# Optimization experiments

Hardware: AMD Instinct MI355X
Metric: run time of the kernel (lower is better)

## Reference

```python
"""Hybrid decoder block: parallel short gated convolution and differential attention branches.

One layer (DEPTH=1) of a pre-norm residual trunk:
  h      = RMSNorm(x)
  P      = h @ W_in   (single combined projection, columns partitioned into
           [conv branch: x_a, C, B, z_a | diff-attn branch: q, k, v, z_b | merge gates g_a, g_b])
  y_a    = W_out_a( silu(z_a) * B * causal_dwconv3( C * x_a ) )
  y_b    = W_out_b( silu(z_b) * DiffAttn(q, k, v) )
  out    = W_o( sigmoid(g_a) * y_a + sigmoid(g_b) * y_b )
  x      = x + out
final: RMSNorm(x).

Inputs:  x (BATCH, SEQ, D_MODEL) float32 plus per-layer stacked weights (leading DEPTH axis).
Output:  (BATCH, SEQ, D_MODEL).
"""
import math
import jax, jax.numpy as jnp
from jax import lax

D_MODEL = 1024
BATCH = 16
SEQ = 4096
DEPTH = 1

CONV_WIDTH = D_MODEL
CONV_K = 3
DA_HEADS = 8
DA_HEAD_DIM = 64
DA_VALUE_DIM = 2 * DA_HEAD_DIM
DA_WIDTH = DA_HEADS * DA_VALUE_DIM
Q_BLOCK = 128
COLS_CONV = 4 * CONV_WIDTH
COLS_ATTN = 3 * DA_WIDTH + DA_WIDTH
COLS_GATE = 2 * D_MODEL
IN_COLS = COLS_CONV + COLS_ATTN + COLS_GATE
NORM_EPS = 1e-6
HEAD_NORM_EPS = 1e-5


def rms_norm(x, w, eps):
    xf = x.astype(jnp.float32)
    y = xf * lax.rsqrt(jnp.mean(xf * xf, axis=-1, keepdims=True) + eps)
    return (y * w.astype(jnp.float32)).astype(x.dtype)


def lambda_init(layer_idx):
    return 0.8 - 0.6 * math.exp(-0.3 * layer_idx)


def causal_short_conv(u, w):
    """Depthwise causal conv over positions. u: (B, S, C), w: (K, C); y_t = sum_j w_j u_{t-K+1+j}."""
    k = w.shape[0]
    s = u.shape[1]
    up = jnp.pad(u, ((0, 0), (k - 1, 0), (0, 0)))
    y = up[:, 0:s] * w[0]
    for j in range(1, k):
        y = y + up[:, j:j + s] * w[j]
    return y


def short_conv_branch(xa, c, b, z, conv_w, w_out):
    u = causal_short_conv(c * xa, conv_w)
    return (jax.nn.silu(z) * b * u) @ w_out


def diff_attention(q, k, v, lam):
    """q, k: (B, S, H, 2, d); v: (B, S, H, 2d); lam scalar. Causal, NoPE.
    Returns (B, S, H, 2d) = (softmax(q1 k1^T) - lam softmax(q2 k2^T)) v per head."""
    s_len = q.shape[1]
    scale = DA_HEAD_DIM ** -0.5
    qh = jnp.transpose(q, (0, 2, 3, 1, 4))
    kh = jnp.transpose(k, (0, 2, 3, 1, 4))
    vh = jnp.transpose(v, (0, 2, 1, 3))
    outs = []
    for i in range(s_len // Q_BLOCK):
        lo, hi = i * Q_BLOCK, (i + 1) * Q_BLOCK
        qb = qh[:, :, :, lo:hi]
        kb = kh[:, :, :, :hi]
        vb = vh[:, :, :hi]
        sc = jnp.einsum('bhcqd,bhckd->bhcqk', qb, kb).astype(jnp.float32) * scale
        mask = jnp.arange(hi)[None, :] <= jnp.arange(lo, hi)[:, None]
        sc = jnp.where(mask, sc, -jnp.inf)
        p = jax.nn.softmax(sc, axis=-1)
        attn = p[:, :, 0] - lam * p[:, :, 1]
        outs.append(jnp.einsum('bhqk,bhkd->bhqd', attn.astype(v.dtype), vb))
    o = jnp.concatenate(outs, axis=2)
    return jnp.transpose(o, (0, 2, 1, 3))


def diff_attention_branch(q, k, v, z, lq1, lk1, lq2, lk2, head_norm_w, w_out, layer_idx):
    bsz, s_len = q.shape[0], q.shape[1]
    lam_init = lambda_init(layer_idx)
    lam = (jnp.exp(jnp.sum(lq1.astype(jnp.float32) * lk1.astype(jnp.float32)))
           - jnp.exp(jnp.sum(lq2.astype(jnp.float32) * lk2.astype(jnp.float32)))
           + lam_init)
    q = q.reshape(bsz, s_len, DA_HEADS, 2, DA_HEAD_DIM)
    k = k.reshape(bsz, s_len, DA_HEADS, 2, DA_HEAD_DIM)
    v = v.reshape(bsz, s_len, DA_HEADS, DA_VALUE_DIM)
    o = diff_attention(q, k, v, lam)
    o = rms_norm(o, head_norm_w, HEAD_NORM_EPS) * (1.0 - lam_init)
    o = o.reshape(bsz, s_len, DA_WIDTH)
    return (jax.nn.silu(z) * o) @ w_out


def setup_inputs(seed: int = 0) -> dict:
    key = jax.random.key(seed)
    ks = jax.random.split(key, 16)
    f32 = jnp.float32
    x = jax.random.normal(ks[0], (BATCH, SEQ, D_MODEL), f32)
    norm_w = 1.0 + 0.02 * jax.random.normal(ks[1], (DEPTH, D_MODEL), f32)
    w_in = jax.random.normal(ks[2], (DEPTH, D_MODEL, IN_COLS), f32) * D_MODEL ** -0.5
    conv_w = jax.random.normal(ks[3], (DEPTH, CONV_K, CONV_WIDTH), f32) * CONV_K ** -0.5
    w_out_a = jax.random.normal(ks[4], (DEPTH, CONV_WIDTH, D_MODEL), f32) * CONV_WIDTH ** -0.5
    lambda_q1 = 0.1 * jax.random.normal(ks[5], (DEPTH, DA_HEAD_DIM), f32)
    lambda_k1 = 0.1 * jax.random.normal(ks[6], (DEPTH, DA_HEAD_DIM), f32)
    lambda_q2 = 0.1 * jax.random.normal(ks[7], (DEPTH, DA_HEAD_DIM), f32)
    lambda_k2 = 0.1 * jax.random.normal(ks[8], (DEPTH, DA_HEAD_DIM), f32)
    head_norm_w = 1.0 + 0.02 * jax.random.normal(ks[9], (DEPTH, DA_VALUE_DIM), f32)
    w_out_b = jax.random.normal(ks[10], (DEPTH, DA_WIDTH, D_MODEL), f32) * DA_WIDTH ** -0.5
    b_gate = 0.02 * jax.random.normal(ks[11], (DEPTH, COLS_GATE), f32)
    w_o = jax.random.normal(ks[12], (DEPTH, D_MODEL, D_MODEL), f32) * D_MODEL ** -0.5
    final_norm_w = 1.0 + 0.02 * jax.random.normal(ks[13], (D_MODEL,), f32)
    return {"x": x, "norm_w": norm_w, "w_in": w_in, "conv_w": conv_w, "w_out_a": w_out_a,
            "lambda_q1": lambda_q1, "lambda_k1": lambda_k1, "lambda_q2": lambda_q2,
            "lambda_k2": lambda_k2, "head_norm_w": head_norm_w, "w_out_b": w_out_b,
            "b_gate": b_gate, "w_o": w_o, "final_norm_w": final_norm_w}


def reference(x, norm_w, w_in, conv_w, w_out_a, lambda_q1, lambda_k1, lambda_q2, lambda_k2,
              head_norm_w, w_out_b, b_gate, w_o, final_norm_w):
    c0 = 0
    c1 = c0 + COLS_CONV
    c2 = c1 + COLS_ATTN
    for layer in range(DEPTH):
        h = rms_norm(x, norm_w[layer], NORM_EPS)
        proj = h @ w_in[layer]
        xa, cg, bg, za = jnp.split(proj[..., c0:c1], 4, axis=-1)
        q, k, v, zb = jnp.split(proj[..., c1:c2], 4, axis=-1)
        gates = jax.nn.sigmoid(proj[..., c2:] + b_gate[layer])
        g_a, g_b = jnp.split(gates, 2, axis=-1)
        y_a = short_conv_branch(xa, cg, bg, za, conv_w[layer], w_out_a[layer])
        y_b = diff_attention_branch(q, k, v, zb, lambda_q1[layer], lambda_k1[layer],
                                    lambda_q2[layer], lambda_k2[layer], head_norm_w[layer],
                                    w_out_b[layer], layer)
        x = x + (g_a * y_a + g_b * y_b) @ w_o[layer]
    return rms_norm(x, final_norm_w, NORM_EPS)
```

## Files before the change

### kernel.hip

```cpp
#include <hip/hip_runtime.h>
#include <cstdio>
#include <cstdint>
#include <hip/hip_cooperative_groups.h>
namespace pg8 {
#define PG8_LAS __attribute__((address_space(3)))
typedef unsigned short bf16_t;
typedef short bf16x8 __attribute__((ext_vector_type(8)));
typedef float f32x4 __attribute__((ext_vector_type(4)));
typedef unsigned u32x4 __attribute__((ext_vector_type(4)));
constexpr int BM = 256, BK = 64, HALF = 128, HTB = HALF * BK * 2  , STAGE_BYTES = 8 * HTB, NXCD = 8, WGM = 8;

__host__ __device__ __forceinline__ int lds_byte(int r, int c) { const int st = (r >> 4) * 2 + (c >> 5), rr = r & 15, cc = c & 31, ob = rr * 64 + cc * 2; return st * 1024 + (ob ^ (((ob >> 9) & 1) << 5)); }
__host__ __device__ __forceinline__ void stage_rc(int b, int& R, int& C) { const int st = b / 1024, sb = b % 1024, swz = sb ^ (((sb >> 9) & 1) << 5); R = (st >> 1) * 16 + swz / 64; C = (st & 1) * 32 + (swz % 64) / 2; }
__host__ __device__ __forceinline__ int perm32(int rho) { const int n = rho >> 4, i = rho & 15; return 8 * (i >> 2) + 4 * n + (i & 3); }

struct Unit { int pm, pn; };
struct Gemm { const bf16_t* A; const bf16_t* Bt; int M, N, K; };

struct StaticOrder {
    int nM, nN, nwg, G, c;
    __host__ __device__ void init(int M, int N, int G_, int c_) { nM = M / BM; nN = N / BM; nwg = nM * nN; G = G_; c = c_; }
    __host__ __device__ bool next(int i, Unit& u) const {
        const long L = (long)i * G + c; if (L >= nwg) return false;
        int wgid = (int)L; { const int q = nwg / NXCD, r = nwg % NXCD, xcd = wgid % NXCD, off = wgid / NXCD; wgid = (xcd < r ? xcd * (q + 1) : r * (q + 1) + (xcd - r) * q) + off; }
        const int nig = WGM * nN, gid = wgid / nig, fm = gid * WGM, gsz = (nM - fm) < WGM ? (nM - fm) : WGM;
        u.pm = fm + ((wgid % nig) % gsz); u.pn = (wgid % nig) / gsz; return true;
    }
    __device__ __forceinline__ void a_ready(const Unit&) const {}
    __device__ __forceinline__ void done(const Unit&) const {}
};

typedef float cvt_f32x2_t __attribute__((ext_vector_type(2))); typedef __bf16 cvt_bf16x2_t __attribute__((ext_vector_type(2)));
__device__ __forceinline__ unsigned cvt_pk_bf16(float lo, float hi) { cvt_f32x2_t v = {lo, hi}; cvt_bf16x2_t b = __builtin_convertvector(v, cvt_bf16x2_t); return __builtin_bit_cast(unsigned, b); }
typedef float f32x2 __attribute__((ext_vector_type(2)));
__device__ __forceinline__ float sigmoid_f(float x) { return __builtin_amdgcn_rcpf(1.0f + __builtin_amdgcn_exp2f(-1.4426950408889634f * x)); }
__device__ __forceinline__ float silu_f(float x) { return x * sigmoid_f(x); }
__device__ __forceinline__ float bf_lo(unsigned w) { return __builtin_bit_cast(float, w << 16); }
__device__ __forceinline__ float bf_hi(unsigned w) { return __builtin_bit_cast(float, w & 0xffff0000u); }
typedef unsigned u32x2 __attribute__((ext_vector_type(2)));

struct EpiInProj {
    static constexpr bool PERM = true, AFTER_DRAIN = false;
    bf16_t* CX; bf16_t* SB; bf16_t* QKVZ; size_t stride; bf16_t* GT; const float* bgate; float qscale;
    __device__ __forceinline__ void operator()(const f32x4 (&acc)[2][2][4][2], const Unit& u, int wr, int wc, int fr, int fq) const {
        const int row0 = u.pm * BM + wr * 64 + fr;
        if (u.pn < 16) {
            const int ch = u.pn * 64 + wc * 16 + fq * 4;
#pragma unroll
            for (int ai = 0; ai < 2; ++ai)
#pragma unroll
                for (int m = 0; m < 4; ++m) {
                    const size_t off = (size_t)(row0 + ai * HALF + m * 16) * 1024 + ch;
                    const f32x4 xa = acc[ai][0][m][0], cg = acc[ai][0][m][1], bg = acc[ai][1][m][0], za = acc[ai][1][m][1];
                    const f32x4 cx = xa * cg;
                    f32x4 sb; sb[0] = silu_f(za[0]) * bg[0]; sb[1] = silu_f(za[1]) * bg[1]; sb[2] = silu_f(za[2]) * bg[2]; sb[3] = silu_f(za[3]) * bg[3];
                    u32x2 w0, w1; w0.x = cvt_pk_bf16(cx[0], cx[1]); w0.y = cvt_pk_bf16(cx[2], cx[3]); w1.x = cvt_pk_bf16(sb[0], sb[1]); w1.y = cvt_pk_bf16(sb[2], sb[3]);
                    *(u32x2*)(CX + off) = w0; *(u32x2*)(SB + off) = w1;
                }
        } else if (u.pn < 32) {
            const int t = (u.pn - 16) >> 2; bf16_t* base = QKVZ + (size_t)t * stride; const float sc = (t == 0) ? qscale : 1.0f;
            const int col0 = ((u.pn - 16) & 3) * BM + wc * 32 + 8 * fq;
#pragma unroll
            for (int ai = 0; ai < 2; ++ai)
#pragma unroll
                for (int m = 0; m < 4; ++m) { bf16_t* rowp = base + (size_t)(row0 + ai * HALF + m * 16) * 1024 + col0;
#pragma unroll
                    for (int bj = 0; bj < 2; ++bj) { const f32x4 v0 = acc[ai][bj][m][0] * sc, v1 = acc[ai][bj][m][1] * sc;
                        u32x4 w; w.x = cvt_pk_bf16(v0[0], v0[1]); w.y = cvt_pk_bf16(v0[2], v0[3]); w.z = cvt_pk_bf16(v1[0], v1[1]); w.w = cvt_pk_bf16(v1[2], v1[3]);
                        *(u32x4*)(rowp + bj * HALF) = w; } }
        } else {
            const int col0 = (u.pn - 32) * BM + wc * 32 + 8 * fq;
            f32x4 bv[2][2];
#pragma unroll
            for (int bj = 0; bj < 2; ++bj)
#pragma unroll
                for (int n = 0; n < 2; ++n) bv[bj][n] = *(const f32x4*)(bgate + col0 + bj * HALF + 4 * n);
#pragma unroll
            for (int ai = 0; ai < 2; ++ai)
#pragma unroll
                for (int m = 0; m < 4; ++m) { bf16_t* rowp = GT + (size_t)(row0 + ai * HALF + m * 16) * 2048 + col0;
#pragma unroll
                    for (int bj = 0; bj < 2; ++bj) { const f32x4 a0 = acc[ai][bj][m][0] + bv[bj][0], a1 = acc[ai][bj][m][1] + bv[bj][1];
                        u32x4 w; w.x = cvt_pk_bf16(sigmoid_f(a0[0]), sigmoid_f(a0[1])); w.y = cvt_pk_bf16(sigmoid_f(a0[2]), sigmoid_f(a0[3]));
                        w.z = cvt_pk_bf16(sigmoid_f(a1[0]), sigmoid_f(a1[1])); w.w = cvt_pk_bf16(sigmoid_f(a1[2]), sigmoid_f(a1[3]));
                        *(u32x4*)(rowp + bj * HALF) = w; } }
        }
    }
};
template <bool PREV> struct EpiGate {
    static constexpr bool PERM = true, AFTER_DRAIN = false;
    bf16_t* O; const bf16_t* G; const bf16_t* P;
    __device__ __forceinline__ void operator()(const f32x4 (&acc)[2][2][4][2], const Unit& u, int wr, int wc, int fr, int fq) const {
        const int row0 = u.pm * BM + wr * 64 + fr, col0 = u.pn * BM + wc * 32 + 8 * fq;
#pragma unroll
        for (int ai = 0; ai < 2; ++ai) {
            u32x4 g[4][2], p[4][2];
#pragma unroll
            for (int m = 0; m < 4; ++m)
#pragma unroll
                for (int bj = 0; bj < 2; ++bj) { const size_t row = (size_t)(row0 + ai * HALF + m * 16); const int c = col0 + bj * HALF;
                    g[m][bj] = *(const u32x4*)(G + row * 2048 + c); if (PREV) p[m][bj] = *(const u32x4*)(P + row * 1024 + c); }
#pragma unroll
            for (int m = 0; m < 4; ++m)
#pragma unroll
                for (int bj = 0; bj < 2; ++bj) { const size_t row = (size_t)(row0 + ai * HALF + m * 16); const int c = col0 + bj * HALF;
                    const u32x4 gv = g[m][bj]; const f32x4 a0 = acc[ai][bj][m][0], a1 = acc[ai][bj][m][1];
                    float o[8] = {a0[0] * bf_lo(gv.x), a0[1] * bf_hi(gv.x), a0[2] * bf_lo(gv.y), a0[3] * bf_hi(gv.y), a1[0] * bf_lo(gv.z), a1[1] * bf_hi(gv.z), a1[2] * bf_lo(gv.w), a1[3] * bf_hi(gv.w)};
                    if (PREV) { const u32x4 pv = p[m][bj];
                        o[0] += bf_lo(pv.x); o[1] += bf_hi(pv.x); o[2] += bf_lo(pv.y); o[3] += bf_hi(pv.y); o[4] += bf_lo(pv.z); o[5] += bf_hi(pv.z); o[6] += bf_lo(pv.w); o[7] += bf_hi(pv.w); }
                    u32x4 w; w.x = cvt_pk_bf16(o[0], o[1]); w.y = cvt_pk_bf16(o[2], o[3]); w.z = cvt_pk_bf16(o[4], o[5]); w.w = cvt_pk_bf16(o[6], o[7]);
                    *(u32x4*)(O + row * 1024 + c) = w; }
            asm volatile("" ::: "memory"); }
    }
};
struct EpiResF32 {
    static constexpr bool PERM = true, AFTER_DRAIN = false;
    float* O; const float* X;
    __device__ __forceinline__ void operator()(const f32x4 (&acc)[2][2][4][2], const Unit& u, int wr, int wc, int fr, int fq) const {
        const int row0 = u.pm * BM + wr * 64 + fr, col0 = u.pn * BM + wc * 32 + 8 * fq;
#pragma unroll
        for (int ai = 0; ai < 2; ++ai)
#pragma unroll
            for (int mp = 0; mp < 2; ++mp) {
                f32x4 xv[2][2][2];
#pragma unroll
                for (int mm = 0; mm < 2; ++mm)
#pragma unroll
                    for (int bj = 0; bj < 2; ++bj)
#pragma unroll
                        for (int n = 0; n < 2; ++n) xv[mm][bj][n] = *(const f32x4*)(X + (size_t)(row0 + ai * HALF + (mp * 2 + mm) * 16) * 1024 + col0 + bj * HALF + 4 * n);
#pragma unroll
                for (int mm = 0; mm < 2; ++mm)
#pragma unroll
                    for (int bj = 0; bj < 2; ++bj)
#pragma unroll
                        for (int n = 0; n < 2; ++n) *(f32x4*)(O + (size_t)(row0 + ai * HALF + (mp * 2 + mm) * 16) * 1024 + col0 + bj * HALF + 4 * n) = xv[mm][bj][n] + acc[ai][bj][mp * 2 + mm][n];
                asm volatile("" ::: "memory"); }
    }
};

template <class Epi, class Sched, bool ALIGN_EPI = false, bool SP2 = false>
__device__ __forceinline__ void gemm_phase(PG8_LAS unsigned char* lds, const Gemm g, const Sched& S, const Epi& E) {
    const int tid = threadIdx.x, wid = __builtin_amdgcn_readfirstlane(tid >> 6), lane = tid & 63, wr = wid >> 2, wc = wid & 3, fr = lane & 15, fq = lane >> 4;
    const int K = g.K, nt = K / BK;
    unsigned voffA[2], voffB[2];
#pragma unroll
    for (int i = 0; i < 2; ++i) { int R, C; stage_rc(tid * 16 + i * 8192, R, C); const int Rb = Epi::PERM ? ((R & ~31) + perm32(R & 31)) : R;
        voffA[i] = (unsigned)(R * K + C) * 2u; voffB[i] = (unsigned)(Rb * K + C) * 2u; }
    const size_t kstep = (size_t)(BK * 2);
    const size_t hstep = (size_t)HALF * K * 2;
    const size_t tstep = 2 * hstep;
    const unsigned ldsw = (unsigned)wid * 1024u;
    const int aoff = lds_byte(wr * 64 + fr, fq * 8), boff = lds_byte(wc * 32 + fr, fq * 8);
#define PG8_SA(b, h) (((b) * 2 + (h)) * HTB)
#define PG8_SB(b, h) ((4 + (b) * 2 + (h)) * HTB)
#define PG8_STAGE(bufoff, gbase, voff) do { _Pragma("unroll") for (int _i = 0; _i < 2; ++_i) \
        __builtin_amdgcn_global_load_lds((const unsigned*)((const char*)(gbase) + (voff)[_i]), (PG8_LAS unsigned*)(lds + (bufoff) + ldsw + _i * 8192), 16, 0, 0); } while (0)
#define PG8_LDA(dst, b, h) do { _Pragma("unroll") for (int m = 0; m < 4; ++m) _Pragma("unroll") for (int k = 0; k < 2; ++k) dst[m][k] = *(const PG8_LAS bf16x8*)(lds + PG8_SA(b, h) + aoff + m * 2048 + k * 1024); } while (0)
#define PG8_LDB(dst, b, h) do { _Pragma("unroll") for (int n = 0; n < 2; ++n) _Pragma("unroll") for (int k = 0; k < 2; ++k) dst[n][k] = *(const PG8_LAS bf16x8*)(lds + PG8_SB(b, h) + boff + n * 2048 + k * 1024); } while (0)
#define PG8_MMA(ai, bj, At, Bt) do { __builtin_amdgcn_s_setprio(1); _Pragma("unroll") for (int m = 0; m < 4; ++m) _Pragma("unroll") for (int n = 0; n < 2; ++n) _Pragma("unroll") for (int k = 0; k < 2; ++k) \
        acc[ai][bj][m][n] = __builtin_amdgcn_mfma_f32_16x16x32_bf16(Bt[n][k], At[m][k], acc[ai][bj][m][n], 0, 0, 0); __builtin_amdgcn_s_setprio(0); } while (0)
#define PG8_WAIT_V(n) asm volatile("s_waitcnt vmcnt(" #n ")" ::: "memory")
#define PG8_WAIT_L(n) asm volatile("s_waitcnt lgkmcnt(" #n ")" ::: "memory")
#define PG8_BAR __builtin_amdgcn_s_barrier()
#define PG8_SCHED __builtin_amdgcn_sched_barrier(0)
    Unit cur, nxt; int ui = 0;
    if (!S.next(0, cur)) return;
    f32x4 acc[2][2][4][2];
#pragma unroll
    for (int a = 0; a < 2; ++a)
#pragma unroll
        for (int b = 0; b < 2; ++b)
#pragma unroll
            for (int m = 0; m < 4; ++m)
#pragma unroll
                for (int n = 0; n < 2; ++n) acc[a][b][m][n] = (f32x4){0.f, 0.f, 0.f, 0.f};
    bf16x8 At[4][2], B0[2][2], B1[2][2];
    const char* cA = (const char*)g.A + (size_t)cur.pm * tstep; const char* cB = (const char*)g.Bt + (size_t)cur.pn * tstep;
    S.a_ready(cur);
    if constexpr (SP2) {
        PG8_STAGE(PG8_SB(0, 0), cB, voffB); PG8_STAGE(PG8_SB(0, 1), cB + hstep, voffB); PG8_STAGE(PG8_SA(0, 0), cA, voffA); PG8_STAGE(PG8_SA(0, 1), cA + hstep, voffA);
        if (wr == 1) PG8_BAR;
        PG8_WAIT_V(2); PG8_BAR;
        PG8_STAGE(PG8_SB(1, 0), cB + kstep, voffB); PG8_STAGE(PG8_SA(1, 0), cA + kstep, voffA); PG8_STAGE(PG8_SB(1, 1), cB + hstep + kstep, voffB);
        PG8_WAIT_V(6); PG8_BAR;
    } else {
        PG8_STAGE(PG8_SB(0, 0), cB, voffB); PG8_STAGE(PG8_SA(0, 0), cA, voffA); PG8_STAGE(PG8_SB(0, 1), cB + hstep, voffB); PG8_STAGE(PG8_SA(0, 1), cA + hstep, voffA);
        if (wr == 1) PG8_BAR;
        PG8_WAIT_V(4); PG8_BAR;
        PG8_STAGE(PG8_SB(1, 0), cB + kstep, voffB); PG8_STAGE(PG8_SA(1, 0), cA + kstep, voffA); PG8_STAGE(PG8_SB(1, 1), cB + hstep + kstep, voffB);
        PG8_WAIT_V(6); PG8_BAR;
    }
    for (;;) {
        const bool has_next = S.next(ui + 1, nxt);
        const char* nA = has_next ? (const char*)g.A + (size_t)nxt.pm * tstep : cA; const char* nB = has_next ? (const char*)g.Bt + (size_t)nxt.pn * tstep : cB;
        for (int t = 0; t < nt; t += 2) {
            const bool last = (t == nt - 2);
            const char* a1 = cA + (size_t)(t + 1) * kstep;
            const char* a2 = last ? nA : cA + (size_t)(t + 2) * kstep; const char* b2 = last ? nB : cB + (size_t)(t + 2) * kstep;
            const char* a3 = a2 + kstep; const char* b3 = b2 + kstep;
            if (last && has_next) S.a_ready(nxt);
            if constexpr (SP2) {
            PG8_LDB(B0, 0, 0); PG8_LDB(B1, 0, 1); PG8_SCHED; PG8_LDA(At, 0, 0); PG8_STAGE(PG8_SA(1, 1), a1 + hstep, voffA);
            PG8_WAIT_V(8); PG8_WAIT_L(0); PG8_BAR; PG8_MMA(0, 0, At, B0); PG8_MMA(0, 1, At, B1); PG8_BAR; PG8_SCHED;
            PG8_LDA(At, 0, 1); PG8_STAGE(PG8_SB(0, 0), b2, voffB); PG8_STAGE(PG8_SB(0, 1), b2 + hstep, voffB); PG8_STAGE(PG8_SA(0, 0), a2, voffA);
            PG8_WAIT_V(8); PG8_WAIT_L(0); PG8_BAR; PG8_MMA(1, 0, At, B0); PG8_MMA(1, 1, At, B1); PG8_BAR; PG8_SCHED;
            PG8_LDB(B0, 1, 0); PG8_LDB(B1, 1, 1); PG8_SCHED; PG8_LDA(At, 1, 0); PG8_STAGE(PG8_SA(0, 1), a2 + hstep, voffA);
            PG8_WAIT_V(8); PG8_WAIT_L(0); PG8_BAR; PG8_MMA(0, 0, At, B0); PG8_MMA(0, 1, At, B1); PG8_BAR; PG8_SCHED;
            PG8_LDA(At, 1, 1); PG8_STAGE(PG8_SB(1, 0), b3, voffB); PG8_STAGE(PG8_SB(1, 1), b3 + hstep, voffB); PG8_STAGE(PG8_SA(1, 0), a3, voffA);
            PG8_WAIT_V(8); PG8_WAIT_L(0); PG8_BAR; PG8_MMA(1, 0, At, B0); PG8_MMA(1, 1, At, B1); PG8_BAR; PG8_SCHED;
            } else {
            PG8_LDB(B0, 0, 0); PG8_SCHED; PG8_LDA(At, 0, 0); PG8_STAGE(PG8_SA(1, 1), a1 + hstep, voffA);
            PG8_WAIT_L(8); PG8_BAR; PG8_WAIT_L(0); PG8_MMA(0, 0, At, B0); PG8_BAR; PG8_SCHED;
            PG8_LDB(B1, 0, 1); PG8_STAGE(PG8_SB(0, 0), b2, voffB);
            PG8_BAR; PG8_WAIT_L(0); PG8_MMA(0, 1, At, B1); PG8_BAR;
            PG8_LDA(At, 0, 1); PG8_STAGE(PG8_SA(0, 0), a2, voffA);
            PG8_BAR; PG8_WAIT_L(0); PG8_MMA(1, 0, At, B0); PG8_BAR; PG8_SCHED;
            PG8_STAGE(PG8_SB(0, 1), b2 + hstep, voffB);
            PG8_WAIT_V(6); PG8_BAR; PG8_MMA(1, 1, At, B1); PG8_BAR;
            PG8_LDB(B0, 1, 0); PG8_SCHED; PG8_LDA(At, 1, 0); PG8_STAGE(PG8_SA(0, 1), a2 + hstep, voffA);
            PG8_WAIT_L(8); PG8_BAR; PG8_WAIT_L(0); PG8_MMA(0, 0, At, B0); PG8_BAR; PG8_SCHED;
            PG8_LDB(B1, 1, 1); PG8_STAGE(PG8_SB(1, 0), b3, voffB);
            PG8_BAR; PG8_WAIT_L(0); PG8_MMA(0, 1, At, B1); PG8_BAR;
            PG8_LDA(At, 1, 1); PG8_STAGE(PG8_SA(1, 0), a3, voffA);
            PG8_BAR; PG8_WAIT_L(0); PG8_MMA(1, 0, At, B0); PG8_BAR; PG8_SCHED;
            PG8_STAGE(PG8_SB(1, 1), b3 + hstep, voffB);
            PG8_WAIT_V(6); PG8_BAR; PG8_MMA(1, 1, At, B1); PG8_BAR;
            }
        }
        if constexpr (ALIGN_EPI) { if (wr == 0) PG8_BAR; }
        if constexpr (!Epi::AFTER_DRAIN) { E(acc, cur, wr, wc, fr, fq); S.done(cur); }
        if (!has_next) break;
#pragma unroll
        for (int a = 0; a < 2; ++a)
#pragma unroll
            for (int b = 0; b < 2; ++b)
#pragma unroll
                for (int m = 0; m < 4; ++m)
#pragma unroll
                    for (int n = 0; n < 2; ++n) acc[a][b][m][n] = (f32x4){0.f, 0.f, 0.f, 0.f};
        cur = nxt; cA = nA; cB = nB; ++ui;
        if constexpr (ALIGN_EPI) { if (wr == 1) PG8_BAR; }
    }
    PG8_WAIT_V(0);
    if constexpr (!ALIGN_EPI) { if (wr == 0) PG8_BAR; }
    PG8_BAR;
    if constexpr (Epi::AFTER_DRAIN) { E.fused(acc, cur, wr, wc, fr, fq, lds, wid, lane); S.done(cur); }
#undef PG8_SA
#undef PG8_SB
#undef PG8_STAGE
#undef PG8_LDA
#undef PG8_LDB
#undef PG8_MMA
#undef PG8_WAIT_V
#undef PG8_WAIT_L
#undef PG8_BAR
#undef PG8_SCHED
}
}

#ifndef PG8_SP2
#define PG8_SP2 true
#endif
#ifndef PG8_ALIGN
#define PG8_ALIGN true
#endif
#include <hip/hip_bf16.h>
#include <cmath>
namespace attn_body {
using bf16=__hip_bfloat16;
using bf16x8=__attribute__((ext_vector_type(8)))short;
using s16x4=__attribute__((ext_vector_type(4)))short;
using f32x16=__attribute__((ext_vector_type(16)))float;
using u32x4=__attribute__((ext_vector_type(4)))unsigned;
constexpr int BATCH=16,NVH=16,SEQ=4096,D=64,DM=1024,OP=2048;
constexpr int NW=8,QBLK=32,QB=QBLK*NW,KVBLK=64,NQB=SEQ/QB;
constexpr int ATTN_PITCH=DM, ATTN_UNIT_ROWS=QB;
__device__ __forceinline__ int crow(int r,int hi){return (r&3)+8*(r>>2)+4*hi;}
#define SBAR() __builtin_amdgcn_sched_barrier(0)
__device__ __forceinline__ void cmask(f32x16&p0,f32x16&p1,int jb,int qrel,int hi){
  const float NEG=-INFINITY; int kb=64*jb+4*hi;
  #pragma unroll
  for(int r=0;r<16;++r){int kv=kb+(r&3)+8*(r>>2); if(kv>qrel)p0[r]=NEG; if(kv+32>qrel)p1[r]=NEG;}
}

constexpr int NSLOT=3, SLOTB=8192, SLOTV=16384;
constexpr int LDS_K=0, LDS_V=NSLOT*SLOTB, LDS_WS=LDS_V+NSLOT*SLOTV, LDS_OST=LDS_WS+NW*64*4, LDS_BYTES=LDS_OST+NW*4096;
constexpr float C2=0.125f*1.4426950408889634f;
__device__ __forceinline__ void glds16(const void*gsrc,unsigned lds_dst){unsigned keep;
  asm volatile("s_mov_b32 %0, m0\n\ts_mov_b32 m0, %2\n\ts_nop 0\n\tglobal_load_lds_dwordx4 %1, off\n\ts_mov_b32 m0, %0":"=&s"(keep):"v"(gsrc),"s"(lds_dst):"memory");}
__device__ __forceinline__ float max3f(float a,float b,float c){float r;asm("v_max3_f32 %0, %1, %2, %3":"=v"(r):"v"(a),"v"(b),"v"(c));return r;}
__device__ __forceinline__ float max2f(float a,float b){float r;asm("v_max_f32_e32 %0, %1, %2":"=v"(r):"v"(a),"v"(b));return r;}
__device__ __forceinline__ float fadd_s(float a,float b){float r;asm("v_add_f32_e32 %0, %1, %2":"=v"(r):"v"(a),"v"(b));return r;}
__device__ __forceinline__ float fsub_s(float a,float b){float r;asm("v_sub_f32_e32 %0, %1, %2":"=v"(r):"v"(a),"v"(b));return r;}
typedef float f32x2_t __attribute__((ext_vector_type(2))); typedef __bf16 bf16x2_t __attribute__((ext_vector_type(2)));
__device__ __forceinline__ unsigned cvtpk_s(float lo,float hi){f32x2_t v={lo,hi};bf16x2_t b=__builtin_convertvector(v,bf16x2_t);return __builtin_bit_cast(unsigned,b);}
#define WAIT_BAR(N) asm volatile("s_waitcnt vmcnt(" #N ") lgkmcnt(0)\n\ts_barrier":::"memory")

__device__ __forceinline__ void qkt(f32x16&p0,f32x16&p1,const char*Kslot,const bf16x8*qr,const f32x16&negm,int r32,int hi){
  const char*kb=Kslot+hi*1024+r32*16;
  #pragma unroll
  for(int d0=0;d0<4;++d0){
    const bf16x8 b0=*reinterpret_cast<const bf16x8*>(kb+d0*2048);
    const bf16x8 b1=*reinterpret_cast<const bf16x8*>(kb+d0*2048+512);
    if(d0==0){p0=__builtin_amdgcn_mfma_f32_32x32x16_bf16(b0,qr[0],negm,0,0,0);p1=__builtin_amdgcn_mfma_f32_32x32x16_bf16(b1,qr[0],negm,0,0,0);}
    else{p0=__builtin_amdgcn_mfma_f32_32x32x16_bf16(b0,qr[d0],p0,0,0,0);p1=__builtin_amdgcn_mfma_f32_32x32x16_bf16(b1,qr[d0],p1,0,0,0);}}
}
typedef __attribute__((address_space(3))) const char* lds_cptr;
// ... 164 lines not shown
  #undef VRD2
  #undef KRD
  #undef MF32
  #undef STEP
  #undef ENDW
  {auto rr=__builtin_amdgcn_permlane32_swap(__float_as_uint(l_reg),__float_as_uint(l_reg),false,false);l_reg=__uint_as_float(rr[0])+__uint_as_float(rr[1]);}
  { int le=lane; asm volatile("":"+v"(le)); const int r32e=le&31,hie=le>>5;
  float*wse=(float*)(shm+LDS_WS)+wid*64;
  if(hie==0)wse[32+r32e]=l_reg;asm volatile("s_waitcnt lgkmcnt(0)":::"memory");
  float rli[16];
  #pragma unroll
  for(int r=0;r<16;++r)rli[r]=__builtin_amdgcn_rcpf(wse[32+crow(r,hie)]);
  bf16*Ow=O+(rowbase+q0+wid*QBLK)*OP+ocol;
  { bf16*stg=(bf16*)(shm+LDS_OST)+wid*2048;
    #pragma unroll
    for(int hf=0;hf<2;++hf){
      #pragma unroll
      for(int r=0;r<16;++r){const int orow=crow(r,hie);
        #pragma unroll
        for(int d0=0;d0<2;++d0)stg[orow*64+d0*32+r32e]=__float2bfloat16(o[2*hf+d0][r]*rli[r]);}
      asm volatile("s_waitcnt lgkmcnt(0)":::"memory");
      #pragma unroll
      for(int i=0;i<4;++i){const int row=i*8+(le>>3),ch=le&7; const u32x4 v=*(const u32x4*)(stg+row*64+ch*8); ATTN_STORE16(Ow+(long)row*OP+hf*64+ch*8,v);}
      asm volatile("s_waitcnt lgkmcnt(0)":::"memory"); } } }
  asm volatile("s_waitcnt lgkmcnt(0)\n\ts_barrier":::"memory");
  #undef DMA_K
  #undef DMA_V
  #undef CMASK
  #undef START
  #undef RESC
  #undef ROT
}
constexpr int ATTN_LDS_BYTES=LDS_BYTES;
struct AttnTensors { const bf16* Q; const bf16* K; const bf16* V; bf16* O; };
struct AttnUnit { int bh; int qb; };
struct StaticOrder {
  int vcu,G;
  __device__ __forceinline__ explicit StaticOrder(int grid,int v):vcu(v),G(grid){}
  __device__ __forceinline__ bool next(int i,AttnUnit&u)const{ const int p=vcu+(i>>1)*G; if(p>=BATCH*NVH*8)return false; const int s=p&7; u.bh=p>>3; u.qb=(i&1)?15-s:s; return true; }
  __device__ __forceinline__ void a_ready(const AttnUnit&)const{}
  __device__ __forceinline__ void done(const AttnUnit&)const{}
};
template<class Sched,int THRL=8> __device__ __forceinline__ void attn_phase(char*lds,const AttnTensors&T,const Sched&S){
  AttnUnit u;
  for(int i=0;S.next(i,u);++i){ S.a_ready(u); { const int b_=u.bh>>4,hc_=u.bh&15,h_=hc_>>1,c_=hc_&1; attn_unit<THRL>(b_,h_*128+c_*64,h_*128,hc_*128,u.qb,T.Q,T.K,T.V,T.O,lds); } S.done(u); }
}
#undef SBAR
#undef WAIT_BAR
}
namespace cg = cooperative_groups;
constexpr int NWAVES = 8;
#ifndef MK_N_LAUNCHES
#define MK_N_LAUNCHES 1
#endif
constexpr int N_PHASES = 9;
constexpr int N_LAUNCHES = MK_N_LAUNCHES;

constexpr int BATCH = 16, T = 4096, D = 1024, NCOLS = 10240;
constexpr int M = BATCH * T;
constexpr float NORM_EPS = 1e-6f, HEAD_EPS = 1e-5f, LAM_INIT = 0.2f;

constexpr size_t MiB = 1u << 20;
constexpr size_t WS_WIN = 2 * MiB, WS_WA = 22 * MiB, WS_WB = 24 * MiB, WS_WO = 26 * MiB;
constexpr size_t WS_XN = 32 * MiB, WS_SB = 160 * MiB, WS_CX = 288 * MiB, WS_Q = 416 * MiB, WS_K = 544 * MiB, WS_V = 672 * MiB, WS_ZB = 800 * MiB, WS_END = 928 * MiB;
constexpr size_t WS_AA = WS_XN;
constexpr size_t WS_O = WS_XN;
constexpr size_t WS_GAYA = WS_CX;
constexpr size_t WS_AB = WS_ZB;
constexpr size_t WS_MM = WS_K;

constexpr int RING_OFF = 0, RING_BYTES = 131072;
constexpr int LDS_BYTES = 147456;

#define GAS __attribute__((address_space(1)))
#define LAS __attribute__((address_space(3)))
typedef unsigned short bf16;
typedef unsigned v4u __attribute__((ext_vector_type(4)));
typedef float f32x4 __attribute__((ext_vector_type(4)));
#define LDS_WAIT() asm volatile("s_waitcnt lgkmcnt(0)" ::: "memory")
__device__ __forceinline__ unsigned f2bf(float f) { unsigned u = __builtin_bit_cast(unsigned, f); return (u + 0x7fffu + ((u >> 16) & 1u)) >> 16; }
__device__ __forceinline__ unsigned pk2(float lo, float hi) { return f2bf(lo) | (f2bf(hi) << 16); }
__device__ __forceinline__ float blo(unsigned w) { return __builtin_bit_cast(float, w << 16); }
__device__ __forceinline__ float bhi(unsigned w) { return __builtin_bit_cast(float, w & 0xffff0000u); }

struct Frame {
    LAS unsigned char* lds;
    int tid, lane, wave, vcu, G;
};
__device__ __forceinline__ float wave_sum(float v) {
#pragma unroll
    for (int o = 1; o < 64; o <<= 1) v += __shfl_xor(v, o);
    return v;
}
__device__ __forceinline__ int win_dest_row(int n) {
    if (n >= 4096) return n;
    const int q = n >> 10, ch = n & 1023, pn = ch >> 6, c6 = ch & 63, wc = c6 >> 4, fq = (c6 >> 2) & 3, j = c6 & 3;
    return 256 * pn + 128 * (q >> 1) + 32 * wc + 8 * fq + 4 * (q & 1) + j;
}
template <bool PERMCONV>
__device__ __forceinline__ void p0_transpose_item(const float* W, int K, int N, bf16* WT, LAS float* scr, int item, int lane) {
// ... 102 lines not shown
    if (IN(2)) {
        const int cgp = F.tid & 127, rs = F.tid >> 7, ch = cgp * 8;
        const float* conv_w = KIN(3); bf16* CX = WSP(WS_CX); bf16* SB = WSP(WS_SB); bf16* AA = WSP(WS_AA);
        float w0[8], w1[8], w2[8];
#pragma unroll
        for (int e = 0; e < 8; ++e) { w0[e] = conv_w[ch + e]; w1[e] = conv_w[1024 + ch + e]; w2[e] = conv_w[2048 + ch + e]; }
        for (int item = F.vcu; item < M / 64; item += F.G) {
            const int r0 = item * 64 + rs * 16;
            const bool first = (r0 % T) == 0;
            v4u p2 = (v4u){0u, 0u, 0u, 0u}, p1 = (v4u){0u, 0u, 0u, 0u};
            if (!first) { p2 = *(const GAS v4u*)(CX + (size_t)(r0 - 2) * 1024 + ch); p1 = *(const GAS v4u*)(CX + (size_t)(r0 - 1) * 1024 + ch); }
#pragma unroll
            for (int hb = 0; hb < 2; ++hb) {
                v4u c[8], s[8];
#pragma unroll
                for (int i = 0; i < 8; ++i) { c[i] = *(const GAS v4u*)(CX + (size_t)(r0 + hb * 8 + i) * 1024 + ch); s[i] = *(const GAS v4u*)(SB + (size_t)(r0 + hb * 8 + i) * 1024 + ch); }
#pragma unroll
                for (int i = 0; i < 8; ++i) {
                    const v4u cur = c[i]; v4u o;
#pragma unroll
                    for (int q = 0; q < 4; ++q) {
                        const float ylo = w0[2 * q] * blo(p2[q]) + w1[2 * q] * blo(p1[q]) + w2[2 * q] * blo(cur[q]);
                        const float yhi = w0[2 * q + 1] * bhi(p2[q]) + w1[2 * q + 1] * bhi(p1[q]) + w2[2 * q + 1] * bhi(cur[q]);
                        o[q] = pk2(ylo * blo(s[i][q]), yhi * bhi(s[i][q]));
                    }
                    *(GAS v4u*)(AA + (size_t)(r0 + hb * 8 + i) * 1024 + ch) = o;
                    p2 = p1; p1 = cur;
                }
            }
        }
    }
    SEAM(2);
    if (IN(3)) {
        bf16* AA = WSP(WS_AA); bf16* Wa_t = WSP(WS_WA); bf16* GAYA = WSP(WS_GAYA); bf16* GT = (bf16*)args.out;
        pg8::Gemm g{AA, Wa_t, M, D, D}; pg8::StaticOrder S; S.init(M, D, F.G, (int)blockIdx.x);
        pg8::EpiGate<false> E{GAYA, GT, nullptr};
        pg8::gemm_phase<pg8::EpiGate<false>, pg8::StaticOrder, PG8_ALIGN, PG8_SP2>(F.lds + RING_OFF, g, S, E);
    }
    SEAM(3);
    if (IN(4)) {
        bf16* QB_ = WSP(WS_Q); bf16* KB = WSP(WS_K); bf16* VB = WSP(WS_V); bf16* OB = WSP(WS_O);
        const attn_body::AttnTensors AT{(const attn_body::bf16*)QB_, (const attn_body::bf16*)KB, (const attn_body::bf16*)VB, (attn_body::bf16*)OB};
        const attn_body::StaticOrder S((int)F.G, F.vcu);
        attn_body::attn_phase<attn_body::StaticOrder>((char*)lds + RING_OFF, AT, S);
    }
    SEAM(4);
    if (IN(5)) {
        const float* lq1 = KIN(5); const float* lk1 = KIN(6); const float* lq2 = KIN(7); const float* lk2 = KIN(8); const float* head_w = KIN(9);
        bf16* OB = WSP(WS_O); bf16* ZB = WSP(WS_ZB); bf16* AB = WSP(WS_AB);
        const float d1 = lq1[F.lane] * lk1[F.lane], d2 = lq2[F.lane] * lk2[F.lane];
        const float lam = __expf(wave_sum(d1)) - __expf(wave_sum(d2)) + LAM_INIT;
        const int rsub = F.tid >> 7, l = F.tid & 127, h = l >> 4, j0 = (l & 15) * 8;
        float hw[8];
#pragma unroll
        for (int e = 0; e < 8; ++e) hw[e] = head_w[j0 + e] * (1.0f - LAM_INIT);
        for (int item = F.vcu; item < M / 32; item += F.G) {
#pragma unroll 2
            for (int ps = 0; ps < 8; ++ps) {
                const size_t row = (size_t)item * 32 + ps * 4 + rsub;
                const v4u o1 = *(const GAS v4u*)(OB + row * 2048 + (h * 2) * 128 + j0), o2 = *(const GAS v4u*)(OB + row * 2048 + (h * 2 + 1) * 128 + j0);
                const v4u z = *(const GAS v4u*)(ZB + row * 1024 + h * 128 + j0);
                float d[8]; float ss = 0.f;
#pragma unroll
                for (int q = 0; q < 4; ++q) { d[2 * q] = blo(o1[q]) - lam * blo(o2[q]); d[2 * q + 1] = bhi(o1[q]) - lam * bhi(o2[q]); ss += d[2 * q] * d[2 * q] + d[2 * q + 1] * d[2 * q + 1]; }
                ss += __shfl_xor(ss, 1); ss += __shfl_xor(ss, 2); ss += __shfl_xor(ss, 4); ss += __shfl_xor(ss, 8);
                const float rstd = 1.f / sqrtf(ss * (1.f / 128.f) + HEAD_EPS);
                v4u o;
#pragma unroll
                for (int q = 0; q < 4; ++q) o[q] = pk2(d[2 * q] * rstd * hw[2 * q] * pg8::silu_f(blo(z[q])), d[2 * q + 1] * rstd * hw[2 * q + 1] * pg8::silu_f(bhi(z[q])));
                *(GAS v4u*)(AB + row * 1024 + h * 128 + j0) = o;
            }
        }
    }
    SEAM(5);
    if (IN(6)) {
        bf16* AB = WSP(WS_AB); bf16* Wb_t = WSP(WS_WB); bf16* MM = WSP(WS_MM); bf16* GAYA = WSP(WS_GAYA); bf16* GT = (bf16*)args.out;
        pg8::Gemm g{AB, Wb_t, M, D, D}; pg8::StaticOrder S; S.init(M, D, F.G, (int)blockIdx.x);
        pg8::EpiGate<true> E{MM, GT + 1024, GAYA};
        pg8::gemm_phase<pg8::EpiGate<true>, pg8::StaticOrder, PG8_ALIGN, PG8_SP2>(F.lds + RING_OFF, g, S, E);
    }
    SEAM(6);
    if (IN(7)) {
        bf16* MM = WSP(WS_MM); bf16* Wo_t = WSP(WS_WO); float* out = args.out; const float* x = KIN(0);
        pg8::Gemm g{MM, Wo_t, M, D, D}; pg8::StaticOrder S; S.init(M, D, F.G, (int)blockIdx.x);
        pg8::EpiResF32 E{out, x};
        pg8::gemm_phase<pg8::EpiResF32, pg8::StaticOrder, PG8_ALIGN, PG8_SP2>(F.lds + RING_OFF, g, S, E);
    }
    SEAM(7);
    if (IN(8)) {
        float* out = args.out; const float* final_w = KIN(13);
        for (int m = gw; m < M; m += 4 * NGW) rms_rows_f32<4>(F.lane, out + (size_t)m * D, (size_t)NGW * D, final_w, out + (size_t)m * D);
    }
#undef IN
#undef SEAM
}

extern "C" void kernel_launch(void* const* d_in, const int* in_sizes, int n_in, void* d_out, int out_size, void* d_ws, size_t ws_size, hipStream_t stream) {
    static int grid = 0;
    if (grid == 0) {
        if (n_in != 14 || in_sizes[0] != M * D || out_size != M * D || ws_size < WS_END) { fprintf(stderr, "kernel_launch: unexpected shapes: n_in %d in0 %d out %d ws %zu\n", n_in, n_in > 0 ? in_sizes[0] : -1, out_size, ws_size); grid = -1; return; }
        int dev = 0, cus = 0, per_cu = 0;
        if (hipGetDevice(&dev) != hipSuccess || hipDeviceGetAttribute(&cus, hipDeviceAttributeMultiprocessorCount, dev) != hipSuccess) { grid = -1; return; }
        if (hipFuncSetAttribute((const void*)hyb_fwd, hipFuncAttributeMaxDynamicSharedMemorySize, LDS_BYTES) != hipSuccess) { fprintf(stderr, "kernel_launch: hipFuncSetAttribute failed\n"); grid = -1; return; }
        if (hipOccupancyMaxActiveBlocksPerMultiprocessor(&per_cu, (const void*)hyb_fwd, NWAVES * 64, LDS_BYTES) != hipSuccess || per_cu < 1) { fprintf(stderr, "kernel_launch: occupancy query says %d\n", per_cu); per_cu = 1; }
        (void)hipGetLastError();
        grid = cus;
    }
    if (grid < 0) return;
    Args a{};
    for (int i = 0; i < 14; ++i) a.in[i] = (const float*)d_in[i];
    a.out = (float*)d_out; a.ws = (unsigned char*)d_ws;
    if (N_LAUNCHES == 1) {
        a.ph_lo = 0; a.ph_hi = N_PHASES;
        void* kargs[] = {&a};
        const hipError_t e = hipLaunchCooperativeKernel((const void*)hyb_fwd, dim3(grid), dim3(NWAVES * 64), kargs, LDS_BYTES, stream);
        if (e != hipSuccess) fprintf(stderr, "kernel_launch: cooperative launch failed: %s (grid %d)\n", hipGetErrorString(e), grid);
    } else {
        for (int li = 0; li < N_PHASES; ++li) {
            a.ph_lo = li; a.ph_hi = li + 1;
            hipLaunchKernelGGL(hyb_fwd, dim3(grid), dim3(NWAVES * 64), LDS_BYTES, stream, a);
        }
    }
// ... 2 lines not shown
```

Measured before the change: 3.322 ms.

## Fuse conv and attention output GEMMs into one dual-source accumulation phase

Replaces the two separate output-projection GEMM phases with a single dual-source GEMM. It computes the conv-branch product first, rescales the accumulators in place by g_a/g_b, then continues accumulating the attention-branch product, and applies g_b in the final epilogue. This avoids writing and re-reading the gated g_a*y_a intermediate and removes one grid-wide phase seam. The attention phase now writes its two component outputs to separate buffers, and the phases are reordered. The ratio trick divides by a bf16 gate clamped at 1e-20, which costs some precision and adds rcp work in the mid-epilogue.

```diff
diff --git a/kernel.hip b/kernel.hip
--- a/kernel.hip
+++ b/kernel.hip
@@ -14,8 +14,8 @@
 __host__ __device__ __forceinline__ void stage_rc(int b, int& R, int& C) { const int st = b / 1024, sb = b % 1024, swz = sb ^ (((sb >> 9) & 1) << 5); R = (st >> 1) * 16 + swz / 64; C = (st & 1) * 32 + (swz % 64) / 2; }
 __host__ __device__ __forceinline__ int perm32(int rho) { const int n = rho >> 4, i = rho & 15; return 8 * (i >> 2) + 4 * n + (i & 3); }
 
-struct Unit { int pm, pn; };
-struct Gemm { const bf16_t* A; const bf16_t* Bt; int M, N, K; };
+struct Unit { int pm, pn, src; };
+struct Gemm { const bf16_t* A; const bf16_t* Bt; int M, N, K; const bf16_t* A2; const bf16_t* Bt2; };
 
 struct StaticOrder {
     int nM, nN, nwg, G, c;
@@ -24,12 +24,19 @@
         const long L = (long)i * G + c; if (L >= nwg) return false;
         int wgid = (int)L; { const int q = nwg / NXCD, r = nwg % NXCD, xcd = wgid % NXCD, off = wgid / NXCD; wgid = (xcd < r ? xcd * (q + 1) : r * (q + 1) + (xcd - r) * q) + off; }
         const int nig = WGM * nN, gid = wgid / nig, fm = gid * WGM, gsz = (nM - fm) < WGM ? (nM - fm) : WGM;
-        u.pm = fm + ((wgid % nig) % gsz); u.pn = (wgid % nig) / gsz; return true;
+        u.pm = fm + ((wgid % nig) % gsz); u.pn = (wgid % nig) / gsz; u.src = 0; return true;
     }
     __device__ __forceinline__ void a_ready(const Unit&) const {}
     __device__ __forceinline__ void done(const Unit&) const {}
 };
 
+struct DualOrder {
+    StaticOrder S0;
+    __host__ __device__ void init(int M, int N, int G_, int c_) { S0.init(M, N, G_, c_); }
+    __host__ __device__ bool next(int i, Unit& u) const { if (!S0.next(i >> 1, u)) return false; u.src = i & 1; return true; }
+    __device__ __forceinline__ void a_ready(const Unit&) const {}
+    __device__ __forceinline__ void done(const Unit&) const {}
+};
 typedef float cvt_f32x2_t __attribute__((ext_vector_type(2))); typedef __bf16 cvt_bf16x2_t __attribute__((ext_vector_type(2)));
 __device__ __forceinline__ unsigned cvt_pk_bf16(float lo, float hi) { cvt_f32x2_t v = {lo, hi}; cvt_bf16x2_t b = __builtin_convertvector(v, cvt_bf16x2_t); return __builtin_bit_cast(unsigned, b); }
 typedef float f32x2 __attribute__((ext_vector_type(2)));
@@ -40,7 +47,7 @@
 typedef unsigned u32x2 __attribute__((ext_vector_type(2)));
 
 struct EpiInProj {
-    static constexpr bool PERM = true, AFTER_DRAIN = false;
+    static constexpr bool PERM = true, AFTER_DRAIN = false, DUAL = false;
     bf16_t* CX; bf16_t* SB; bf16_t* QKVZ; size_t stride; bf16_t* GT; const float* bgate; float qscale;
     __device__ __forceinline__ void operator()(const f32x4 (&acc)[2][2][4][2], const Unit& u, int wr, int wc, int fr, int fq) const {
         const int row0 = u.pm * BM + wr * 64 + fr;
@@ -87,34 +94,54 @@
         }
     }
 };
-template <bool PREV> struct EpiGate {
-    static constexpr bool PERM = true, AFTER_DRAIN = false;
-    bf16_t* O; const bf16_t* G; const bf16_t* P;
+struct EpiDual {
+    static constexpr bool PERM = true, AFTER_DRAIN = false, DUAL = true;
+    bf16_t* O; const bf16_t* G;
+    __device__ __forceinline__ void mid(f32x4 (&acc)[2][2][4][2], const Unit& u, int wr, int wc, int fr, int fq) const {
+        const int row0 = u.pm * BM + wr * 64 + fr, col0 = u.pn * BM + wc * 32 + 8 * fq;
+#pragma unroll
+        for (int ai = 0; ai < 2; ++ai)
+#pragma unroll
+            for (int mp = 0; mp < 2; ++mp) {
+                u32x4 ga[2][2], gb[2][2];
+#pragma unroll
+                for (int mm = 0; mm < 2; ++mm)
+#pragma unroll
+                    for (int bj = 0; bj < 2; ++bj) { const bf16_t* gp = G + (size_t)(row0 + ai * HALF + (mp * 2 + mm) * 16) * 2048 + col0 + bj * HALF;
+                        ga[mm][bj] = *(const u32x4*)gp; gb[mm][bj] = *(const u32x4*)(gp + 1024); }
+#pragma unroll
+                for (int mm = 0; mm < 2; ++mm)
+#pragma unroll
+                    for (int bj = 0; bj < 2; ++bj) { const u32x4 a = ga[mm][bj], b = gb[mm][bj]; const int m = mp * 2 + mm;
+#define RT(x, y) ((x) * __builtin_amdgcn_rcpf(__builtin_fmaxf((y), 1e-20f)))
+                        acc[ai][bj][m][0][0] *= RT(bf_lo(a.x), bf_lo(b.x)); acc[ai][bj][m][0][1] *= RT(bf_hi(a.x), bf_hi(b.x)); acc[ai][bj][m][0][2] *= RT(bf_lo(a.y), bf_lo(b.y)); acc[ai][bj][m][0][3] *= RT(bf_hi(a.y), bf_hi(b.y));
+                        acc[ai][bj][m][1][0] *= RT(bf_lo(a.z), bf_lo(b.z)); acc[ai][bj][m][1][1] *= RT(bf_hi(a.z), bf_hi(b.z)); acc[ai][bj][m][1][2] *= RT(bf_lo(a.w), bf_lo(b.w)); acc[ai][bj][m][1][3] *= RT(bf_hi(a.w), bf_hi(b.w));
+#undef RT
+                    }
+                asm volatile("" ::: "memory"); }
+    }
     __device__ __forceinline__ void operator()(const f32x4 (&acc)[2][2][4][2], const Unit& u, int wr, int wc, int fr, int fq) const {
         const int row0 = u.pm * BM + wr * 64 + fr, col0 = u.pn * BM + wc * 32 + 8 * fq;
 #pragma unroll
         for (int ai = 0; ai < 2; ++ai) {
-            u32x4 g[4][2], p[4][2];
+            u32x4 g[4][2];
 #pragma unroll
             for (int m = 0; m < 4; ++m)
 #pragma unroll
-                for (int bj = 0; bj < 2; ++bj) { const size_t row = (size_t)(row0 + ai * HALF + m * 16); const int c = col0 + bj * HALF;
-                    g[m][bj] = *(const u32x4*)(G + row * 2048 + c); if (PREV) p[m][bj] = *(const u32x4*)(P + row * 1024 + c); }
+                for (int bj = 0; bj < 2; ++bj) g[m][bj] = *(const u32x4*)(G + (size_t)(row0 + ai * HALF + m * 16) * 2048 + 1024 + col0 + bj * HALF);
 #pragma unroll
             for (int m = 0; m < 4; ++m)
 #pragma unroll
                 for (int bj = 0; bj < 2; ++bj) { const size_t row = (size_t)(row0 + ai * HALF + m * 16); const int c = col0 + bj * HALF;
                     const u32x4 gv = g[m][bj]; const f32x4 a0 = acc[ai][bj][m][0], a1 = acc[ai][bj][m][1];
-                    float o[8] = {a0[0] * bf_lo(gv.x), a0[1] * bf_hi(gv.x), a0[2] * bf_lo(gv.y), a0[3] * bf_hi(gv.y), a1[0] * bf_lo(gv.z), a1[1] * bf_hi(gv.z), a1[2] * bf_lo(gv.w), a1[3] * bf_hi(gv.w)};
-                    if (PREV) { const u32x4 pv = p[m][bj];
-                        o[0] += bf_lo(pv.x); o[1] += bf_hi(pv.x); o[2] += bf_lo(pv.y); o[3] += bf_hi(pv.y); o[4] += bf_lo(pv.z); o[5] += bf_hi(pv.z); o[6] += bf_lo(pv.w); o[7] += bf_hi(pv.w); }
-                    u32x4 w; w.x = cvt_pk_bf16(o[0], o[1]); w.y = cvt_pk_bf16(o[2], o[3]); w.z = cvt_pk_bf16(o[4], o[5]); w.w = cvt_pk_bf16(o[6], o[7]);
+                    u32x4 w; w.x = cvt_pk_bf16(a0[0] * bf_lo(gv.x), a0[1] * bf_hi(gv.x)); w.y = cvt_pk_bf16(a0[2] * bf_lo(gv.y), a0[3] * bf_hi(gv.y));
+                    w.z = cvt_pk_bf16(a1[0] * bf_lo(gv.z), a1[1] * bf_hi(gv.z)); w.w = cvt_pk_bf16(a1[2] * bf_lo(gv.w), a1[3] * bf_hi(gv.w));
                     *(u32x4*)(O + row * 1024 + c) = w; }
             asm volatile("" ::: "memory"); }
     }
 };
 struct EpiResF32 {
-    static constexpr bool PERM = true, AFTER_DRAIN = false;
+    static constexpr bool PERM = true, AFTER_DRAIN = false, DUAL = false;
     float* O; const float* X;
     __device__ __forceinline__ void operator()(const f32x4 (&acc)[2][2][4][2], const Unit& u, int wr, int wc, int fr, int fq) const {
         const int row0 = u.pm * BM + wr * 64 + fr, col0 = u.pn * BM + wc * 32 + 8 * fq;
@@ -176,7 +203,7 @@
 #pragma unroll
                 for (int n = 0; n < 2; ++n) acc[a][b][m][n] = (f32x4){0.f, 0.f, 0.f, 0.f};
     bf16x8 At[4][2], B0[2][2], B1[2][2];
-    const char* cA = (const char*)g.A + (size_t)cur.pm * tstep; const char* cB = (const char*)g.Bt + (size_t)cur.pn * tstep;
+    const char* cA = (const char*)(cur.src ? g.A2 : g.A) + (size_t)cur.pm * tstep; const char* cB = (const char*)(cur.src ? g.Bt2 : g.Bt) + (size_t)cur.pn * tstep;
     S.a_ready(cur);
     if constexpr (SP2) {
         PG8_STAGE(PG8_SB(0, 0), cB, voffB); PG8_STAGE(PG8_SB(0, 1), cB + hstep, voffB); PG8_STAGE(PG8_SA(0, 0), cA, voffA); PG8_STAGE(PG8_SA(0, 1), cA + hstep, voffA);
@@ -193,7 +220,7 @@
     }
     for (;;) {
         const bool has_next = S.next(ui + 1, nxt);
-        const char* nA = has_next ? (const char*)g.A + (size_t)nxt.pm * tstep : cA; const char* nB = has_next ? (const char*)g.Bt + (size_t)nxt.pn * tstep : cB;
+        const char* nA = has_next ? (const char*)(nxt.src ? g.A2 : g.A) + (size_t)nxt.pm * tstep : cA; const char* nB = has_next ? (const char*)(nxt.src ? g.Bt2 : g.Bt) + (size_t)nxt.pn * tstep : cB;
         for (int t = 0; t < nt; t += 2) {
             const bool last = (t == nt - 2);
             const char* a1 = cA + (size_t)(t + 1) * kstep;
@@ -229,8 +256,10 @@
             }
         }
         if constexpr (ALIGN_EPI) { if (wr == 0) PG8_BAR; }
-        if constexpr (!Epi::AFTER_DRAIN) { E(acc, cur, wr, wc, fr, fq); S.done(cur); }
+        bool keep_acc = false;
+        if constexpr (!Epi::AFTER_DRAIN) { if constexpr (Epi::DUAL) { if (cur.src == 0) { E.mid(acc, cur, wr, wc, fr, fq); keep_acc = true; } else E(acc, cur, wr, wc, fr, fq); } else E(acc, cur, wr, wc, fr, fq); S.done(cur); }
         if (!has_next) break;
+        if (!keep_acc) {
 #pragma unroll
         for (int a = 0; a < 2; ++a)
 #pragma unroll
@@ -239,6 +268,7 @@
                 for (int m = 0; m < 4; ++m)
 #pragma unroll
                     for (int n = 0; n < 2; ++n) acc[a][b][m][n] = (f32x4){0.f, 0.f, 0.f, 0.f};
+        }
         cur = nxt; cA = nA; cB = nB; ++ui;
         if constexpr (ALIGN_EPI) { if (wr == 1) PG8_BAR; }
     }
@@ -273,7 +303,7 @@
 using s16x4=__attribute__((ext_vector_type(4)))short;
 using f32x16=__attribute__((ext_vector_type(16)))float;
 using u32x4=__attribute__((ext_vector_type(4)))unsigned;
-constexpr int BATCH=16,NVH=16,SEQ=4096,D=64,DM=1024,OP=2048;
+constexpr int BATCH=16,NVH=16,SEQ=4096,D=64,DM=1024,OP=1024;
 constexpr int NW=8,QBLK=32,QB=QBLK*NW,KVBLK=64,NQB=SEQ/QB;
 constexpr int ATTN_PITCH=DM, ATTN_UNIT_ROWS=QB;
 __device__ __forceinline__ int crow(int r,int hi){return (r&3)+8*(r>>2)+4*hi;}
@@ -504,7 +534,7 @@
   #undef ROT
 }
 constexpr int ATTN_LDS_BYTES=LDS_BYTES;
-struct AttnTensors { const bf16* Q; const bf16* K; const bf16* V; bf16* O; };
+struct AttnTensors { const bf16* Q; const bf16* K; const bf16* V; bf16* O; bf16* O2; };
 struct AttnUnit { int bh; int qb; };
 struct StaticOrder {
   int vcu,G;
@@ -515,7 +545,7 @@
 };
 template<class Sched,int THRL=8> __device__ __forceinline__ void attn_phase(char*lds,const AttnTensors&T,const Sched&S){
   AttnUnit u;
-  for(int i=0;S.next(i,u);++i){ S.a_ready(u); { const int b_=u.bh>>4,hc_=u.bh&15,h_=hc_>>1,c_=hc_&1; attn_unit<THRL>(b_,h_*128+c_*64,h_*128,hc_*128,u.qb,T.Q,T.K,T.V,T.O,lds); } S.done(u); }
+  for(int i=0;S.next(i,u);++i){ S.a_ready(u); { const int b_=u.bh>>4,hc_=u.bh&15,h_=hc_>>1,c_=hc_&1; attn_unit<THRL>(b_,h_*128+c_*64,h_*128,h_*128,u.qb,T.Q,T.K,T.V,c_?T.O2:T.O,lds); } S.done(u); }
 }
 #undef SBAR
 #undef WAIT_BAR
@@ -525,7 +555,7 @@
 #ifndef MK_N_LAUNCHES
 #define MK_N_LAUNCHES 1
 #endif
-constexpr int N_PHASES = 9;
+constexpr int N_PHASES = 8;
 constexpr int N_LAUNCHES = MK_N_LAUNCHES;
 
 constexpr int BATCH = 16, T = 4096, D = 1024, NCOLS = 10240;
@@ -536,8 +566,7 @@
 constexpr size_t WS_WIN = 2 * MiB, WS_WA = 22 * MiB, WS_WB = 24 * MiB, WS_WO = 26 * MiB;
 constexpr size_t WS_XN = 32 * MiB, WS_SB = 160 * MiB, WS_CX = 288 * MiB, WS_Q = 416 * MiB, WS_K = 544 * MiB, WS_V = 672 * MiB, WS_ZB = 800 * MiB, WS_END = 928 * MiB;
 constexpr size_t WS_AA = WS_XN;
-constexpr size_t WS_O = WS_XN;
-constexpr size_t WS_GAYA = WS_CX;
+constexpr size_t WS_O1 = WS_CX, WS_O2 = WS_SB;
 constexpr size_t WS_AB = WS_ZB;
 constexpr size_t WS_MM = WS_K;
 
@@ -706,22 +735,15 @@
     }
     SEAM(2);
     if (IN(3)) {
-        bf16* AA = WSP(WS_AA); bf16* Wa_t = WSP(WS_WA); bf16* GAYA = WSP(WS_GAYA); bf16* GT = (bf16*)args.out;
-        pg8::Gemm g{AA, Wa_t, M, D, D}; pg8::StaticOrder S; S.init(M, D, F.G, (int)blockIdx.x);
-        pg8::EpiGate<false> E{GAYA, GT, nullptr};
-        pg8::gemm_phase<pg8::EpiGate<false>, pg8::StaticOrder, PG8_ALIGN, PG8_SP2>(F.lds + RING_OFF, g, S, E);
+        bf16* QB_ = WSP(WS_Q); bf16* KB = WSP(WS_K); bf16* VB = WSP(WS_V); bf16* O1 = WSP(WS_O1); bf16* O2 = WSP(WS_O2);
+        const attn_body::AttnTensors AT{(const attn_body::bf16*)QB_, (const attn_body::bf16*)KB, (const attn_body::bf16*)VB, (attn_body::bf16*)O1, (attn_body::bf16*)O2};
+        const attn_body::StaticOrder S((int)F.G, F.vcu);
+        attn_body::attn_phase<attn_body::StaticOrder>((char*)lds + RING_OFF, AT, S);
     }
     SEAM(3);
     if (IN(4)) {
-        bf16* QB_ = WSP(WS_Q); bf16* KB = WSP(WS_K); bf16* VB = WSP(WS_V); bf16* OB = WSP(WS_O);
-        const attn_body::AttnTensors AT{(const attn_body::bf16*)QB_, (const attn_body::bf16*)KB, (const attn_body::bf16*)VB, (attn_body::bf16*)OB};
-        const attn_body::StaticOrder S((int)F.G, F.vcu);
-        attn_body::attn_phase<attn_body::StaticOrder>((char*)lds + RING_OFF, AT, S);
-    }
-    SEAM(4);
-    if (IN(5)) {
         const float* lq1 = KIN(5); const float* lk1 = KIN(6); const float* lq2 = KIN(7); const float* lk2 = KIN(8); const float* head_w = KIN(9);
-        bf16* OB = WSP(WS_O); bf16* ZB = WSP(WS_ZB); bf16* AB = WSP(WS_AB);
+        bf16* O1 = WSP(WS_O1); bf16* O2 = WSP(WS_O2); bf16* ZB = WSP(WS_ZB); bf16* AB = WSP(WS_AB);
         const float d1 = lq1[F.lane] * lk1[F.lane], d2 = lq2[F.lane] * lk2[F.lane];
         const float lam = __expf(wave_sum(d1)) - __expf(wave_sum(d2)) + LAM_INIT;
         const int rsub = F.tid >> 7, l = F.tid & 127, h = l >> 4, j0 = (l & 15) * 8;
@@ -732,7 +754,7 @@
 #pragma unroll 2
             for (int ps = 0; ps < 8; ++ps) {
                 const size_t row = (size_t)item * 32 + ps * 4 + rsub;
-                const v4u o1 = *(const GAS v4u*)(OB + row * 2048 + (h * 2) * 128 + j0), o2 = *(const GAS v4u*)(OB + row * 2048 + (h * 2 + 1) * 128 + j0);
+                const v4u o1 = *(const GAS v4u*)(O1 + row * 1024 + h * 128 + j0), o2 = *(const GAS v4u*)(O2 + row * 1024 + h * 128 + j0);
                 const v4u z = *(const GAS v4u*)(ZB + row * 1024 + h * 128 + j0);
                 float d[8]; float ss = 0.f;
 #pragma unroll
@@ -746,22 +768,22 @@
             }
         }
     }
+    SEAM(4);
+    if (IN(5)) {
+        bf16* AA = WSP(WS_AA); bf16* Wa_t = WSP(WS_WA); bf16* AB = WSP(WS_AB); bf16* Wb_t = WSP(WS_WB); bf16* MM = WSP(WS_MM); bf16* GT = (bf16*)args.out;
+        pg8::Gemm g{AA, Wa_t, M, D, D, AB, Wb_t}; pg8::DualOrder S; S.init(M, D, F.G, (int)blockIdx.x);
+        pg8::EpiDual E{MM, GT};
+        pg8::gemm_phase<pg8::EpiDual, pg8::DualOrder, PG8_ALIGN, PG8_SP2>(F.lds + RING_OFF, g, S, E);
+    }
     SEAM(5);
     if (IN(6)) {
-        bf16* AB = WSP(WS_AB); bf16* Wb_t = WSP(WS_WB); bf16* MM = WSP(WS_MM); bf16* GAYA = WSP(WS_GAYA); bf16* GT = (bf16*)args.out;
-        pg8::Gemm g{AB, Wb_t, M, D, D}; pg8::StaticOrder S; S.init(M, D, F.G, (int)blockIdx.x);
-        pg8::EpiGate<true> E{MM, GT + 1024, GAYA};
-        pg8::gemm_phase<pg8::EpiGate<true>, pg8::StaticOrder, PG8_ALIGN, PG8_SP2>(F.lds + RING_OFF, g, S, E);
-    }
-    SEAM(6);
-    if (IN(7)) {
         bf16* MM = WSP(WS_MM); bf16* Wo_t = WSP(WS_WO); float* out = args.out; const float* x = KIN(0);
         pg8::Gemm g{MM, Wo_t, M, D, D}; pg8::StaticOrder S; S.init(M, D, F.G, (int)blockIdx.x);
         pg8::EpiResF32 E{out, x};
         pg8::gemm_phase<pg8::EpiResF32, pg8::StaticOrder, PG8_ALIGN, PG8_SP2>(F.lds + RING_OFF, g, S, E);
     }
-    SEAM(7);
-    if (IN(8)) {
+    SEAM(6);
+    if (IN(7)) {
         float* out = args.out; const float* final_w = KIN(13);
         for (int m = gw; m < M; m += 4 * NGW) rms_rows_f32<4>(F.lane, out + (size_t)m * D, (size_t)NGW * D, final_w, out + (size_t)m * D);
     }
```

After: 3.203 ms. 1.04x faster.
